# Optimization experiments

Hardware: AMD Instinct MI355X
Metric: run time of the kernel (lower is better)

## Reference

```python
"""Two layers of a hybrid decoder trunk with four parallel token mixers merged by
Griffin-style per-channel sigmoid gates, each layer followed by a SwiGLU FFN.

Per layer (pre-RMSNorm residual block):
  h  = RMSNorm(x)
  z  = h @ W_in   (single combined projection, columns partitioned among all
                   head groups of all mixers plus the four branch gates)
  A: DSA-style sparse attention (lightning indexer -> top-k key gather, QK-norm, NoPE)
  B: multi-scale causal pooling mixer (PoolFormer style, windows 2/4/8/16)
  C: chunked causal spatial-gating MLP (gMLP style, chunks of 128)
  D: stick-breaking attention (strictly causal, log-space cumulative sums)
  each branch -> D_MODEL via its own projection, merged as sum_n sigmoid(g_n) * y_n,
  then one output projection; x = x + merged
  x = x + SwiGLU(RMSNorm(x))

Input x: (BATCH, SEQ, D_MODEL) float32.  Output: (BATCH, SEQ, D_MODEL).
"""
import jax, jax.numpy as jnp
from jax import lax
import numpy as np

D_MODEL = 1024
BATCH = 4
SEQ = 4096
DEPTH = 2

N_BRANCH = 4
MIX_WIDTH = D_MODEL // N_BRANCH
EPS = 1e-6
Q_BLOCK = 128

A_HEAD_DIM = 64
A_HEADS = MIX_WIDTH // A_HEAD_DIM
IDX_HEADS = 8
IDX_DIM = 32
TOPK_MAX = 256

POOL_WINDOWS = (2, 4, 8, 16)
POOL_GROUPS = len(POOL_WINDOWS)
POOL_GROUP_DIM = MIX_WIDTH // POOL_GROUPS

GMLP_CHUNK = 128
GMLP_GROUPS = 4
GMLP_GROUP_DIM = MIX_WIDTH // GMLP_GROUPS

SB_HEAD_DIM = 64
SB_HEADS = MIX_WIDTH // SB_HEAD_DIM

D_FF = ((8 * D_MODEL + 3 * 256 - 1) // (3 * 256)) * 256

SPLIT_SIZES = (
    MIX_WIDTH, MIX_WIDTH, MIX_WIDTH,
    IDX_HEADS * IDX_DIM,
    IDX_DIM,
    IDX_HEADS,
    MIX_WIDTH,
    MIX_WIDTH, MIX_WIDTH,
    MIX_WIDTH, MIX_WIDTH, MIX_WIDTH,
    N_BRANCH * D_MODEL,
)
D_IN = sum(SPLIT_SIZES)


def _split_points():
    return [int(c) for c in np.cumsum(np.array(SPLIT_SIZES))[:-1]]


def rms_norm(x, g):
    xf = x.astype(jnp.float32)
    y = xf * lax.rsqrt(jnp.mean(xf * xf, axis=-1, keepdims=True) + EPS)
    return (y * g.astype(jnp.float32)).astype(x.dtype)


def layer_norm(x, g):
    xf = x.astype(jnp.float32)
    mu = jnp.mean(xf, axis=-1, keepdims=True)
    xc = xf - mu
    y = xc * lax.rsqrt(jnp.mean(xc * xc, axis=-1, keepdims=True) + EPS)
    return (y * g.astype(jnp.float32)).astype(x.dtype)


def sparse_indexed_attention(q, k, v, q_idx, k_idx, w_idx, q_norm, k_norm):
    """q,k,v: (B,S,H,Dh); q_idx: (B,S,HI,DI); k_idx: (B,S,DI); w_idx: (B,S,HI).
    Indexer I[t,s] = sum_h w[t,h] relu(q_idx[t,h].k_idx[s]) over causal s<=t;
    each query keeps the top-k keys (k = min(256, L/4)) and attends over the gathered keys."""
    B, S, H, Dh = q.shape
    topk = min(TOPK_MAX, S // 4)
    q = rms_norm(q, q_norm)
    k = rms_norm(k, k_norm)
    scale = Dh ** -0.5
    n_blocks = S // Q_BLOCK
    s_pos = jnp.arange(S)
    k_idx_f = k_idx.astype(jnp.float32)

    def block(i):
        start = i * Q_BLOCK
        qb = lax.dynamic_slice_in_dim(q, start, Q_BLOCK, axis=1)
        qib = lax.dynamic_slice_in_dim(q_idx, start, Q_BLOCK, axis=1).astype(jnp.float32)
        wb = lax.dynamic_slice_in_dim(w_idx, start, Q_BLOCK, axis=1).astype(jnp.float32)
        t_pos = start + jnp.arange(Q_BLOCK)
        head_scores = jax.nn.relu(jnp.einsum('bthd,bsd->bths', qib, k_idx_f))
        idx_score = jnp.einsum('bth,bths->bts', wb, head_scores)
        causal = s_pos[None, :] <= t_pos[:, None]
        idx_score = jnp.where(causal[None], idx_score, -jnp.inf)
        _, sel = lax.top_k(idx_score, topk)
        valid = sel <= t_pos[None, :, None]
        k_sel = jax.vmap(lambda kk, ii: kk[ii])(k, sel)
        v_sel = jax.vmap(lambda vv, ii: vv[ii])(v, sel)
        logits = jnp.einsum('bthd,btkhd->bhtk', qb, k_sel).astype(jnp.float32) * scale
        logits = jnp.where(valid[:, None], logits, -jnp.inf)
        p = jax.nn.softmax(logits, axis=-1).astype(v.dtype)
        return jnp.einsum('bhtk,btkhd->bthd', p, v_sel)

    out = lax.map(block, jnp.arange(n_blocks))
    return out.transpose(1, 0, 2, 3, 4).reshape(B, S, H * Dh)


def multiscale_pool(p, w_grp, scale):
    """p: (B,S,MIX_WIDTH). Group g: causal trailing mean over POOL_WINDOWS[g]
    positions (clipped at the sequence start) minus the token, per-group linear map,
    per-channel scale."""
    B, S, _ = p.shape
    pg = p.reshape(B, S, POOL_GROUPS, POOL_GROUP_DIM).astype(jnp.float32)
    csum = jnp.pad(jnp.cumsum(pg, axis=1), ((0, 0), (1, 0), (0, 0), (0, 0)))
    pos = jnp.arange(S)
    means = []
    for g, w in enumerate(POOL_WINDOWS):
        lo_idx = jnp.maximum(pos + 1 - w, 0)
        cnt = jnp.minimum(pos + 1, w).astype(jnp.float32)
        means.append((csum[:, 1:, g] - csum[:, lo_idx, g]) / cnt[None, :, None])
    pooled = jnp.stack(means, axis=2) - pg
    y = jnp.einsum('bsgc,gcd->bsgd', pooled, w_grp.astype(jnp.float32))
    return (y.reshape(B, S, MIX_WIDTH) * scale.astype(jnp.float32)).astype(p.dtype)


def chunked_spatial_gating(u, v, ln_g, w_s, b_s):
    """u, v: (B,S,MIX_WIDTH). Within chunks of GMLP_CHUNK positions:
    u * (tril(W_s[g]) @ LN(v)_g + b_g) per head group g."""
    B, S, _ = v.shape
    v = layer_norm(v, ln_g)
    vg = v.reshape(B, S // GMLP_CHUNK, GMLP_CHUNK, GMLP_GROUPS, GMLP_GROUP_DIM)
    mask = jnp.tril(jnp.ones((GMLP_CHUNK, GMLP_CHUNK), dtype=w_s.dtype))
    mixed = jnp.einsum('gts,bnsgd->bntgd', w_s * mask[None], vg)
    mixed = mixed + b_s.T[None, None, :, :, None]
    return u * mixed.reshape(B, S, MIX_WIDTH)


def stick_breaking_attention(q, k, v):
    """q,k,v: (B,S,H,Dh). A[t,s] = beta_ts * prod_{s<j<t}(1 - beta_tj), s < t,
    beta = sigmoid(q.k / sqrt(Dh)), computed in log space with reverse cumulative sums."""
    B, S, H, Dh = q.shape
    scale = Dh ** -0.5
    n_blocks = S // Q_BLOCK
    s_pos = jnp.arange(S)

    def block(i):
        start = i * Q_BLOCK
        qb = lax.dynamic_slice_in_dim(q, start, Q_BLOCK, axis=1)
        t_pos = start + jnp.arange(Q_BLOCK)
        z = jnp.einsum('bthd,bshd->bhts', qb, k).astype(jnp.float32) * scale
        strict = (s_pos[None, :] < t_pos[:, None])[None, None]
        log_1m = jnp.where(strict, jax.nn.log_sigmoid(-z), 0.0)
        tail = lax.cumsum(log_1m, axis=3, reverse=True) - log_1m
        a = jnp.where(strict, jnp.exp(jax.nn.log_sigmoid(z) + tail), 0.0)
        return jnp.einsum('bhts,bshd->bthd', a.astype(v.dtype), v)

    out = lax.map(block, jnp.arange(n_blocks))
    return out.transpose(1, 0, 2, 3, 4).reshape(B, S, H * Dh)


def hybrid_mixer(h, w_in, q_norm, k_norm, pool_w, pool_scale,
                 gm_norm, gm_ws, gm_b, w_branch, w_out):
    B, S, _ = h.shape
    z = h @ w_in
    (aq, ak, av, iq, ik, iw, pin, gu, gv, sq, sk, sv, gl) = jnp.split(z, _split_points(), axis=-1)
    o_a = sparse_indexed_attention(
        aq.reshape(B, S, A_HEADS, A_HEAD_DIM), ak.reshape(B, S, A_HEADS, A_HEAD_DIM),
        av.reshape(B, S, A_HEADS, A_HEAD_DIM), iq.reshape(B, S, IDX_HEADS, IDX_DIM),
        ik, iw, q_norm, k_norm)
    o_b = multiscale_pool(pin, pool_w, pool_scale)
    o_c = chunked_spatial_gating(jax.nn.gelu(gu), jax.nn.gelu(gv), gm_norm, gm_ws, gm_b)
    o_d = stick_breaking_attention(
        sq.reshape(B, S, SB_HEADS, SB_HEAD_DIM), sk.reshape(B, S, SB_HEADS, SB_HEAD_DIM),
        sv.reshape(B, S, SB_HEADS, SB_HEAD_DIM))
    o = jnp.stack([o_a, o_b, o_c, o_d], axis=2)
    proj = jnp.einsum('bsnw,nwd->bsnd', o, w_branch)
    gate = jax.nn.sigmoid(gl.astype(jnp.float32)).reshape(B, S, N_BRANCH, D_MODEL)
    merged = jnp.sum(gate.astype(proj.dtype) * proj, axis=2)
    return merged @ w_out


def swiglu_ffn(h, w_gate, w_up, w_down):
    return (jax.nn.silu(h @ w_gate) * (h @ w_up)) @ w_down


def setup_inputs(seed: int = 0) -> dict:
    key = jax.random.key(seed)
    ks = jax.random.split(key, 17)
    f32 = jnp.float32

    def nrm(k, shape, s):
        return jax.random.normal(k, shape, f32) * s

    return {
        "x": nrm(ks[0], (BATCH, SEQ, D_MODEL), 1.0),
        "mix_norm": 1.0 + nrm(ks[1], (DEPTH, D_MODEL), 0.05),
        "w_in": nrm(ks[2], (DEPTH, D_MODEL, D_IN), D_MODEL ** -0.5),
        "attn_q_norm": 1.0 + nrm(ks[3], (DEPTH, A_HEAD_DIM), 0.05),
        "attn_k_norm": 1.0 + nrm(ks[4], (DEPTH, A_HEAD_DIM), 0.05),
        "pool_w": nrm(ks[5], (DEPTH, POOL_GROUPS, POOL_GROUP_DIM, POOL_GROUP_DIM), POOL_GROUP_DIM ** -0.5),
        "pool_scale": 1.0 + nrm(ks[6], (DEPTH, MIX_WIDTH), 0.05),
        "gmlp_norm": 1.0 + nrm(ks[7], (DEPTH, MIX_WIDTH), 0.05),
        "gmlp_w_s": nrm(ks[8], (DEPTH, GMLP_GROUPS, GMLP_CHUNK, GMLP_CHUNK), GMLP_CHUNK ** -0.5),
        "gmlp_b": 1.0 + nrm(ks[9], (DEPTH, GMLP_GROUPS, GMLP_CHUNK), 0.1),
        "w_branch": nrm(ks[10], (DEPTH, N_BRANCH, MIX_WIDTH, D_MODEL), MIX_WIDTH ** -0.5),
        "w_out": nrm(ks[11], (DEPTH, D_MODEL, D_MODEL), D_MODEL ** -0.5),
        "ffn_norm": 1.0 + nrm(ks[12], (DEPTH, D_MODEL), 0.05),
        "w_ffn_gate": nrm(ks[13], (DEPTH, D_MODEL, D_FF), D_MODEL ** -0.5),
        "w_ffn_up": nrm(ks[14], (DEPTH, D_MODEL, D_FF), D_MODEL ** -0.5),
        "w_ffn_down": nrm(ks[15], (DEPTH, D_FF, D_MODEL), D_FF ** -0.5),
    }


def reference(x, mix_norm, w_in, attn_q_norm, attn_k_norm, pool_w, pool_scale,
              gmlp_norm, gmlp_w_s, gmlp_b, w_branch, w_out, ffn_norm,
              w_ffn_gate, w_ffn_up, w_ffn_down):
    for l in range(DEPTH):
        h = rms_norm(x, mix_norm[l])
        x = x + hybrid_mixer(h, w_in[l], attn_q_norm[l], attn_k_norm[l], pool_w[l],
                             pool_scale[l], gmlp_norm[l], gmlp_w_s[l], gmlp_b[l],
                             w_branch[l], w_out[l])
        h = rms_norm(x, ffn_norm[l])
        x = x + swiglu_ffn(h, w_ffn_gate[l], w_ffn_up[l], w_ffn_down[l])
    return x
```

## Files before the change

kernel.hip:

```cpp
#include <hip/hip_runtime.h>
#include <hip/hip_cooperative_groups.h>
#include <cstdio>
#include <cstdint>
namespace pg8 {
#define PG8_LAS __attribute__((address_space(3)))
typedef unsigned short bf16_t;
typedef short bf16x8 __attribute__((ext_vector_type(8)));
typedef float f32x4 __attribute__((ext_vector_type(4)));
typedef unsigned u32x4 __attribute__((ext_vector_type(4)));
constexpr int BM = 256, BK = 64, HALF = 128, HTB = HALF * BK * 2  , STAGE_BYTES = 8 * HTB, NXCD = 8, WGM = 8;

__host__ __device__ __forceinline__ int lds_byte(int r, int c) { const int st = (r >> 4) * 2 + (c >> 5), rr = r & 15, cc = c & 31, ob = rr * 64 + cc * 2; return st * 1024 + (ob ^ (((ob >> 9) & 1) << 5)); }
__host__ __device__ __forceinline__ void stage_rc(int b, int& R, int& C) { const int st = b / 1024, sb = b % 1024, swz = sb ^ (((sb >> 9) & 1) << 5); R = (st >> 1) * 16 + swz / 64; C = (st & 1) * 32 + (swz % 64) / 2; }
__host__ __device__ __forceinline__ int perm32(int rho) { const int n = rho >> 4, i = rho & 15; return 8 * (i >> 2) + 4 * n + (i & 3); }

struct Unit { int pm, pn; };
struct Gemm { const bf16_t* A; const bf16_t* Bt; int M, N, K; };

struct StaticOrder {
    int nM, nN, nwg, G, c;
    __host__ __device__ void init(int M, int N, int G_, int c_) { nM = M / BM; nN = N / BM; nwg = nM * nN; G = G_; c = c_; }
    __host__ __device__ bool next(int i, Unit& u) const {
        const long L = (long)i * G + c; if (L >= nwg) return false;
        int wgid = (int)L; { const int q = nwg / NXCD, r = nwg % NXCD, xcd = wgid % NXCD, off = wgid / NXCD; wgid = (xcd < r ? xcd * (q + 1) : r * (q + 1) + (xcd - r) * q) + off; }
// ... 49 lines not shown
        if (wr == 1) PG8_BAR;
        PG8_WAIT_V(2); PG8_BAR;
        PG8_STAGE(PG8_SB(1, 0), cB + kstep, voffB); PG8_STAGE(PG8_SA(1, 0), cA + kstep, voffA); PG8_STAGE(PG8_SB(1, 1), cB + hstep + kstep, voffB);
        PG8_WAIT_V(6); PG8_BAR;
    } else {
        PG8_STAGE(PG8_SB(0, 0), cB, voffB); PG8_STAGE(PG8_SA(0, 0), cA, voffA); PG8_STAGE(PG8_SB(0, 1), cB + hstep, voffB); PG8_STAGE(PG8_SA(0, 1), cA + hstep, voffA);
        if (wr == 1) PG8_BAR;
        PG8_WAIT_V(4); PG8_BAR;
        PG8_STAGE(PG8_SB(1, 0), cB + kstep, voffB); PG8_STAGE(PG8_SA(1, 0), cA + kstep, voffA); PG8_STAGE(PG8_SB(1, 1), cB + hstep + kstep, voffB);
        PG8_WAIT_V(6); PG8_BAR;
    }
    for (;;) {
        const bool has_next = S.next(ui + 1, nxt);
        const char* nA = has_next ? (const char*)g.A + (size_t)nxt.pm * tstep : cA; const char* nB = has_next ? (const char*)g.Bt + (size_t)nxt.pn * tstep : cB;
        for (int t = 0; t < nt; t += 2) {
            const bool last = (t == nt - 2);
            const char* a1 = cA + (size_t)(t + 1) * kstep;
            const char* a2 = last ? nA : cA + (size_t)(t + 2) * kstep; const char* b2 = last ? nB : cB + (size_t)(t + 2) * kstep;
            const char* a3 = a2 + kstep; const char* b3 = b2 + kstep;
            if (last && has_next) S.a_ready(nxt);
            if constexpr (SP2) {
            PG8_LDB(B0, 0, 0); PG8_LDB(B1, 0, 1); PG8_SCHED; PG8_LDA(At, 0, 0); PG8_STAGE(PG8_SA(1, 1), a1 + hstep, voffA);
            PG8_WAIT_V(8); PG8_WAIT_L(0); PG8_BAR; PG8_MMA(0, 0, At, B0); PG8_MMA(0, 1, At, B1); PG8_BAR; PG8_SCHED;
            PG8_LDA(At, 0, 1); PG8_STAGE(PG8_SB(0, 0), b2, voffB); PG8_STAGE(PG8_SB(0, 1), b2 + hstep, voffB); PG8_STAGE(PG8_SA(0, 0), a2, voffA);
            PG8_WAIT_V(8); PG8_WAIT_L(0); PG8_BAR; PG8_MMA(1, 0, At, B0); PG8_MMA(1, 1, At, B1); PG8_BAR; PG8_SCHED;
            PG8_LDB(B0, 1, 0); PG8_LDB(B1, 1, 1); PG8_SCHED; PG8_LDA(At, 1, 0); PG8_STAGE(PG8_SA(0, 1), a2 + hstep, voffA);
            PG8_WAIT_V(8); PG8_WAIT_L(0); PG8_BAR; PG8_MMA(0, 0, At, B0); PG8_MMA(0, 1, At, B1); PG8_BAR; PG8_SCHED;
            PG8_LDA(At, 1, 1); PG8_STAGE(PG8_SB(1, 0), b3, voffB); PG8_STAGE(PG8_SB(1, 1), b3 + hstep, voffB); PG8_STAGE(PG8_SA(1, 0), a3, voffA);
            PG8_WAIT_V(8); PG8_WAIT_L(0); PG8_BAR; PG8_MMA(1, 0, At, B0); PG8_MMA(1, 1, At, B1); PG8_BAR; PG8_SCHED;
            } else {
// ... 58 lines not shown

constexpr size_t MiB = (size_t)1 << 20;
constexpr size_t WS_WIN = 1 * MiB;
constexpr size_t WS_WB = WS_WIN + (size_t)NINP * 1024 * 2;
constexpr size_t WS_WOUT = WS_WB + 2 * MiB;
constexpr size_t WS_WGU = WS_WOUT + 2 * MiB;
constexpr size_t WS_WD = WS_WGU + 11 * MiB;
constexpr size_t WS_WP = WS_WD + (size_t)1024 * 2816 * 2;
constexpr size_t WS_WS = WS_WP + 32768;
static_assert(WS_WS + 131072 <= 36 * MiB, "weights region");
constexpr size_t WS_XN = 36 * MiB;
constexpr size_t WS_R1 = 68 * MiB;
constexpr size_t WS_G = WS_R1, WS_KA = WS_R1 + 64 * MiB, WS_VTA = WS_KA + 8 * MiB, WS_IQ = WS_VTA + 8 * MiB;
constexpr size_t WS_S = 156 * MiB;
constexpr size_t WS_PIN = WS_S, WS_GU = WS_S + 8 * MiB, WS_GV = WS_S + 16 * MiB, WS_SQ = WS_S + 24 * MiB, WS_SK = WS_S + 32 * MiB,
                 WS_VTS = WS_S + 40 * MiB, WS_QA = WS_S + 48 * MiB, WS_OB = WS_S + 56 * MiB, WS_MASK = 220 * MiB, WS_IK = 228 * MiB, WS_IW = 229 * MiB, WS_OA = 230 * MiB, WS_OC = 238 * MiB, WS_OD = 246 * MiB, WS_END = 254 * MiB;

__device__ __forceinline__ float bf2f(unsigned short v) { return __uint_as_float((unsigned)v << 16); }
__device__ __forceinline__ float bflo(unsigned v) { return __uint_as_float(v << 16); }
__device__ __forceinline__ float bfhi(unsigned v) { return __uint_as_float(v & 0xffff0000u); }
__device__ __forceinline__ unsigned short f2bf(float f) { return (unsigned short)(cvt_pk_bf16(f, 0.f) & 0xffffu); }
__device__ __forceinline__ float sigmoidf_(float x) { return __builtin_amdgcn_rcpf(1.f + __builtin_amdgcn_exp2f(-x * LOG2E)); }
__device__ __forceinline__ float gelu_tanh(float x) { const float u = 0.7978845608028654f * (x + 0.044715f * x * x * x); return x * __builtin_amdgcn_rcpf(1.f + __builtin_amdgcn_exp2f(-2.f * LOG2E * u)); }
__device__ __forceinline__ f32x4 mfma16(bf16x8 a, bf16x8 b, f32x4 c) { return __builtin_amdgcn_mfma_f32_16x16x32_bf16(a, b, c, 0, 0, 0); }
__device__ __forceinline__ bf16x8 mk8(unsigned a, unsigned b, unsigned c, unsigned d) { u32x4 v = {a, b, c, d}; return __builtin_bit_cast(bf16x8, v); }

struct EpiIn {
    static constexpr bool PERM = true, AFTER_DRAIN = false;
    unsigned char* ws; const float *qn, *kn;
    __device__ __forceinline__ void operator()(const f32x4 (&acc)[2][2][4][2], const Unit& u, int wr, int wc, int fr, int fq) const {
        bf16_t* const QA = (bf16_t*)(ws + WS_QA); bf16_t* const KA = (bf16_t*)(ws + WS_KA); bf16_t* const VTA = (bf16_t*)(ws + WS_VTA); bf16_t* const IQ = (bf16_t*)(ws + WS_IQ);
        bf16_t* const PIN = (bf16_t*)(ws + WS_PIN); bf16_t* const GU = (bf16_t*)(ws + WS_GU); bf16_t* const GV = (bf16_t*)(ws + WS_GV); bf16_t* const SQ = (bf16_t*)(ws + WS_SQ);
        bf16_t* const SK = (bf16_t*)(ws + WS_SK); bf16_t* const VTS = (bf16_t*)(ws + WS_VTS); bf16_t* const IK = (bf16_t*)(ws + WS_IK); float* const IW = (float*)(ws + WS_IW); unsigned char* const G = ws + WS_G;
        const int pn = u.pn; const int row0 = u.pm * 256 + wr * 64 + fr; const int cl = wc * 32 + 8 * fq;
        if (pn >= 11) {
            unsigned char* gp = G + (size_t)row0 * 4096 + (pn - 11) * 256 + cl;
#pragma unroll
            for (int ai = 0; ai < 2; ++ai)
#pragma unroll
                for (int m = 0; m < 4; ++m)
#pragma unroll
                    for (int bj = 0; bj < 2; ++bj) {
                        unsigned w2[2];
// ... 71 lines not shown
#pragma unroll
                for (int m = 0; m < 4; ++m) { bf16_t* rp = T + (size_t)(row0 + ai * 128 + m * 16) * 256 + cl;
#pragma unroll
                    for (int bj = 0; bj < 2; ++bj) { f32x4 v0 = acc[ai][bj][m][0] * sc, v1 = acc[ai][bj][m][1] * sc;
                        if (act) {
#pragma unroll
                            for (int i = 0; i < 4; ++i) { v0[i] = gelu_tanh(v0[i]); v1[i] = gelu_tanh(v1[i]); } }
                        u32x4 w; w.x = cvt_pk_bf16(v0[0], v0[1]); w.y = cvt_pk_bf16(v0[2], v0[3]); w.z = cvt_pk_bf16(v1[0], v1[1]); w.w = cvt_pk_bf16(v1[2], v1[3]);
                        *(u32x4*)(rp + bj * 128) = w; }
                }
        }
    }
};

struct EpiMerge {
    static constexpr bool PERM = true, AFTER_DRAIN = false;
    const unsigned char* G; bf16_t* MG; int nb;
    __device__ __forceinline__ void operator()(const f32x4 (&acc)[2][2][4][2], const Unit& u, int wr, int wc, int fr, int fq) const {
        const int row0 = u.pm * 256 + wr * 64 + fr; const int col0 = u.pn * 256 + wc * 32 + 8 * fq;
        const unsigned char* gp0 = G + (size_t)row0 * 4096 + nb * 1024 + col0; bf16_t* mp0 = MG + (size_t)row0 * 1024 + col0;
#pragma unroll
        for (int ai = 0; ai < 2; ++ai)
#pragma unroll
            for (int m = 0; m < 4; ++m) {
#pragma unroll
                for (int bj = 0; bj < 2; ++bj)
#pragma unroll
                    for (int n = 0; n < 2; ++n) {
                        const size_t ro = (size_t)(ai * 128 + m * 16);
                        const unsigned gb = *(const unsigned*)(gp0 + ro * 4096 + bj * 128 + 4 * n);
                        f32x4 v = acc[ai][bj][m][n];
#pragma unroll
                        for (int i = 0; i < 4; ++i) v[i] *= (float)((gb >> (8 * i)) & 255u) * (1.f / 255.f);
                        bf16_t* mp = mp0 + ro * 1024 + bj * 128 + 4 * n;
                        if (nb > 0) { const u32x2 o = *(const u32x2*)mp; v[0] += bflo(o.x); v[1] += bfhi(o.x); v[2] += bflo(o.y); v[3] += bfhi(o.y); }
                        *(u32x2*)mp = (u32x2){cvt_pk_bf16(v[0], v[1]), cvt_pk_bf16(v[2], v[3])};
                    }
                asm volatile("" ::: "memory"); }
    }
};

struct EpiResid {
    static constexpr bool PERM = true, AFTER_DRAIN = false;
    const float* base; float* out;
    __device__ __forceinline__ void operator()(const f32x4 (&acc)[2][2][4][2], const Unit& u, int wr, int wc, int fr, int fq) const {
        const int row0 = u.pm * 256 + wr * 64 + fr; const int col0 = u.pn * 256 + wc * 32 + 8 * fq;
#pragma unroll
        for (int ai = 0; ai < 2; ++ai)
#pragma unroll
            for (int m = 0; m < 4; ++m) { const size_t off = (size_t)(row0 + ai * 128 + m * 16) * 1024 + col0;
#pragma unroll
                for (int bj = 0; bj < 2; ++bj) { const f32x4 b0 = *(const f32x4*)(base + off + bj * 128), b1 = *(const f32x4*)(base + off + bj * 128 + 4);
                    *(f32x4*)(out + off + bj * 128) = b0 + acc[ai][bj][m][0]; *(f32x4*)(out + off + bj * 128 + 4) = b1 + acc[ai][bj][m][1]; }
                asm volatile("" ::: "memory"); }
    }
};

struct EpiSwiGLU {
    static constexpr bool PERM = true, AFTER_DRAIN = false;
    bf16_t* ACT;
    __device__ __forceinline__ void operator()(const f32x4 (&acc)[2][2][4][2], const Unit& u, int wr, int wc, int fr, int fq) const {
        const int row0 = u.pm * 256 + wr * 64 + fr; const int f0 = u.pn * 128 + wc * 32 + 8 * fq;
#pragma unroll
        for (int ai = 0; ai < 2; ++ai)
#pragma unroll
            for (int m = 0; m < 4; ++m) { f32x4 r[2];
#pragma unroll
                for (int n = 0; n < 2; ++n) { const f32x4 g = acc[ai][0][m][n], up = acc[ai][1][m][n];
#pragma unroll
                    for (int i = 0; i < 4; ++i) r[n][i] = g[i] * sigmoidf_(g[i]) * up[i]; }
                u32x4 w; w.x = cvt_pk_bf16(r[0][0], r[0][1]); w.y = cvt_pk_bf16(r[0][2], r[0][3]); w.z = cvt_pk_bf16(r[1][0], r[1][1]); w.w = cvt_pk_bf16(r[1][2], r[1][3]);
                *(u32x4*)(ACT + (size_t)(row0 + ai * 128 + m * 16) * DFF + f0) = w; }
    }
};
// ... 42 lines not shown
__device__ __forceinline__ void convert_weights(const Ptrs& P, unsigned char* ws, LAS float* scr, int gw, int ngw, int lane, int gtid, int ngt) {
    bf16_t* WinT = (bf16_t*)(ws + WS_WIN); bf16_t* WbT = (bf16_t*)(ws + WS_WB); bf16_t* WoutT = (bf16_t*)(ws + WS_WOUT); bf16_t* WguT = (bf16_t*)(ws + WS_WGU);
    bf16_t* WdT = (bf16_t*)(ws + WS_WD); bf16_t* WpT = (bf16_t*)(ws + WS_WP); bf16_t* Wtril = (bf16_t*)(ws + WS_WS);
    constexpr int I_A = 216 * 16, I_B = 512, I_C = 512, I_D = 176 * 16, I_E = 32 * 44, I_F = 8, NIT = I_A + I_B + I_C + I_D + I_E + I_F;
    for (int it = gw; it < NIT; it += ngw) {
        int r = it;
        if (r < I_A) { const int rb = r >> 4, kb = r & 15, tile = rb >> 3, sub = rb & 7; int col0, nv = 32;
            if (tile <= 1) col0 = tile * 256 + (sub & 3) * 64 + (sub >> 2) * 32;
            else if (tile == 2) col0 = 512 + sub * 32;
            else if (tile == 3) col0 = 768 + sub * 32;
            else if (tile <= 9) col0 = 1064 + (tile - 4) * 256 + sub * 32;
            else if (tile == 10) { col0 = sub == 0 ? 1024 : 1056; nv = sub == 0 ? 32 : (sub == 1 ? 8 : 0); }
            else col0 = 2600 + (tile - 11) * 256 + sub * 32;
            cvt_item(P.w_in, DIN, col0, nv, 1024, WinT, rb * 32, kb, scr, lane); continue; }
        r -= I_A;
        if (r < I_B) { const int n = r >> 7, q = r & 127, rb = q >> 2, kb = q & 3;
            cvt_item(P.w_branch + (size_t)n * 256 * 1024, 1024, rb * 32, 32, 256, WbT + (size_t)n * 1024 * 256, rb * 32, kb, scr, lane); continue; }
        r -= I_B;
        if (r < I_C) { const int rb = r >> 4, kb = r & 15; cvt_item(P.w_out, 1024, rb * 32, 32, 1024, WoutT, rb * 32, kb, scr, lane); continue; }
        r -= I_C;
        if (r < I_D) { const int rb = r >> 4, kb = r & 15, tile = rb >> 3, sub = rb & 7;
            cvt_item((sub >> 2) ? P.w_up : P.w_gate, DFF, tile * 128 + (sub & 3) * 32, 32, 1024, WguT, rb * 32, kb, scr, lane); continue; }
        r -= I_D;
        if (r < I_E) { const int rb = r / 44, kb = r % 44; cvt_item(P.w_down, 1024, rb * 32, 32, DFF, WdT, rb * 32, kb, scr, lane); continue; }
        r -= I_E;
        { const int gp = r >> 1, rb = r & 1; cvt_item(P.pool_w + gp * 4096, 64, rb * 32, 32, 64, WpT + gp * 4096, rb * 32, 0, scr, lane); }
    }
    for (int e = gtid; e < 4 * 128 * 128; e += ngt) { const int s = e & 127, t = (e >> 7) & 127; Wtril[e] = (s <= t) ? f2bf(P.gm_ws[e]) : (unsigned short)0; }
}

__device__ __forceinline__ unsigned mono_key(float s) { const unsigned b = __float_as_uint(s); return b ^ ((unsigned)((int)b >> 31) | 0x80000000u); }

// ... 157 lines not shown
                    const bf16x8 pf = mk8(cvt_pk_bf16(p0[0], p0[1]), cvt_pk_bf16(p0[2], p0[3]), cvt_pk_bf16(p1[0], p1[1]), cvt_pk_bf16(p1[2], p1[3]));
#pragma unroll
                    for (int d = 0; d < 4; ++d) { const bf16_t* vr = vb_ + (d * 16 + q) * 72 + p * 32 + 4 * g;
                        const u32x2 lo = *(const u32x2*)vr, hi = *(const u32x2*)(vr + 16);
                        o[d] = mfma16(mk8(lo.x, lo.y, hi.x, hi.y), pf, o[d]); }
                }
            }
            if (more) { *(u32x4*)(Kt + (buf ^ 1) * 64 * 72 + srow * 72 + sch * 8) = kreg; *(u32x4*)(Vt + (buf ^ 1) * 64 * 72 + srow * 72 + sch * 8) = vreg; }
            __syncthreads();
            mcur = mnext;
        }
        lsum += __shfl_xor(lsum, 16); lsum += __shfl_xor(lsum, 32);
        const float inv = 1.f / lsum;
#pragma unroll
        for (int d = 0; d < 4; ++d) { const f32x4 v = o[d] * inv;
            *(u32x2*)(OA + (size_t)(row0 + q) * 256 + h * 64 + d * 16 + 4 * g) = (u32x2){cvt_pk_bf16(v[0], v[1]), cvt_pk_bf16(v[2], v[3])}; }
    }
}

__device__ __forceinline__ void phase_b(const bf16_t* PIN, const bf16_t* WpT, const float* pscale, bf16_t* OB, int gw, int ngw, int lane) {
    const int q = lane & 15, g4 = lane >> 4;
    for (int L = gw; L < 4096; L += ngw) {
        const int gp = L & 3, tg = L >> 2; const int row = tg * 16 + q; const int t = row & (SEQ - 1);
        const int win = 2 << gp; const int cnt = (t + 1 < win) ? t + 1 : win; const float inv = 1.f / (float)cnt;
        f32x4 acc[4];
#pragma unroll
        for (int d = 0; d < 4; ++d) acc[d] = (f32x4){0.f, 0.f, 0.f, 0.f};
#pragma unroll
        for (int ch = 0; ch < 2; ++ch) {
            const bf16_t* p = PIN + (size_t)row * 256 + gp * 64 + ch * 32 + 8 * g4;
            const u32x4 ov = *(const u32x4*)p;
            float own[8], sum[8];
            own[0] = bflo(ov.x); own[1] = bfhi(ov.x); own[2] = bflo(ov.y); own[3] = bfhi(ov.y); own[4] = bflo(ov.z); own[5] = bfhi(ov.z); own[6] = bflo(ov.w); own[7] = bfhi(ov.w);
#pragma unroll
            for (int k = 0; k < 8; ++k) sum[k] = own[k];
            for (int i = 1; i < win; ++i) {
                if (i <= t) { const u32x4 v = *(const u32x4*)(p - (size_t)i * 256);
                    sum[0] += bflo(v.x); sum[1] += bfhi(v.x); sum[2] += bflo(v.y); sum[3] += bfhi(v.y); sum[4] += bflo(v.z); sum[5] += bfhi(v.z); sum[6] += bflo(v.w); sum[7] += bfhi(v.w); }
            }
            float pl[8];
#pragma unroll
            for (int k = 0; k < 8; ++k) pl[k] = sum[k] * inv - own[k];
            const bf16x8 bfr = mk8(cvt_pk_bf16(pl[0], pl[1]), cvt_pk_bf16(pl[2], pl[3]), cvt_pk_bf16(pl[4], pl[5]), cvt_pk_bf16(pl[6], pl[7]));
#pragma unroll
            for (int d = 0; d < 4; ++d) { const bf16x8 afr = *(const bf16x8*)(WpT + gp * 4096 + (d * 16 + q) * 64 + ch * 32 + 8 * g4); acc[d] = mfma16(afr, bfr, acc[d]); }
        }
#pragma unroll
        for (int d = 0; d < 4; ++d) { const int d0 = d * 16 + 4 * g4; const f32x4 sc = *(const f32x4*)(pscale + gp * 64 + d0); const f32x4 v = acc[d] * sc;
            *(u32x2*)(OB + (size_t)row * 256 + gp * 64 + d0) = (u32x2){cvt_pk_bf16(v[0], v[1]), cvt_pk_bf16(v[2], v[3])}; }
    }
}

__device__ __forceinline__ void phase_c(unsigned char* lds, const bf16_t* GV, const bf16_t* GU, bf16_t* OC, const float* gamma, const bf16_t* Wtril, const float* gbias, int tid, int bid, int G) {
    bf16_t* LT = (bf16_t*)lds;
    const int lane = tid & 63, w = __builtin_amdgcn_readfirstlane(tid >> 6), q = lane & 15, g4 = lane >> 4;
    for (int L = bid; L < 512; L += G) {
        const int gp = L & 3, chk = L >> 2; const int R0 = chk * 128;
        {
            const int row = tid >> 2, part = tid & 3;
            const bf16_t* src = GV + (size_t)(R0 + row) * 256 + part * 64;
            float x[64];
#pragma unroll
            for (int k8 = 0; k8 < 8; ++k8) { const u32x4 v = *(const u32x4*)(src + 8 * k8);
                x[8 * k8 + 0] = bflo(v.x); x[8 * k8 + 1] = bfhi(v.x); x[8 * k8 + 2] = bflo(v.y); x[8 * k8 + 3] = bfhi(v.y); x[8 * k8 + 4] = bflo(v.z); x[8 * k8 + 5] = bfhi(v.z); x[8 * k8 + 6] = bflo(v.w); x[8 * k8 + 7] = bfhi(v.w); }
// ... 16 lines not shown
        __syncthreads();
        {
            f32x4 acc[4];
#pragma unroll
            for (int d = 0; d < 4; ++d) acc[d] = (f32x4){0.f, 0.f, 0.f, 0.f};
            const int t = 16 * w + q; const int nsb = ((16 * w + 15) >> 5) + 1;
            for (int sb = 0; sb < nsb; ++sb) {
                const bf16x8 bfr = *(const bf16x8*)(Wtril + ((size_t)gp * 128 + t) * 128 + sb * 32 + 8 * g4);
#pragma unroll
                for (int d = 0; d < 4; ++d) { const bf16x8 afr = *(const bf16x8*)(LT + (d * 16 + q) * 136 + sb * 32 + 8 * g4); acc[d] = mfma16(afr, bfr, acc[d]); }
            }
            const float bias = gbias[gp * 128 + t];
#pragma unroll
            for (int d = 0; d < 4; ++d) { const size_t eo = (size_t)(R0 + t) * 256 + gp * 64 + d * 16 + 4 * g4; const u32x2 uu = *(const u32x2*)(GU + eo);
                const float r0 = bflo(uu.x) * (acc[d][0] + bias), r1 = bfhi(uu.x) * (acc[d][1] + bias), r2 = bflo(uu.y) * (acc[d][2] + bias), r3 = bfhi(uu.y) * (acc[d][3] + bias);
                *(u32x2*)(OC + eo) = (u32x2){cvt_pk_bf16(r0, r1), cvt_pk_bf16(r2, r3)}; }
        }
        __syncthreads();
    }
}

__device__ __forceinline__ void sb_tile(const f32x4 z, int kbase, int tq, int g, float& carry, float (&a)[4]) {
    float lm[4]; bool msk[4];
#pragma unroll
    for (int j = 0; j < 4; ++j) { msk[j] = (kbase + 4 * g + j) >= tq;
        const float e = __builtin_amdgcn_exp2f(-fabsf(z[j]) * LOG2E); const float sp = fmaxf(z[j], 0.f) + __builtin_amdgcn_logf(1.f + e) * LN2;
        lm[j] = msk[j] ? 0.f : -sp; }
    const float suf2 = lm[3], suf1 = lm[3] + lm[2], suf0 = suf1 + lm[1]; const float T = suf0 + lm[0];
    const float x16 = __shfl_xor(T, 16); const float Pp = T + x16; const float Qq = __shfl_xor(Pp, 32);
    const float Sg = ((g & 1) ? 0.f : x16) + ((g & 2) ? 0.f : Qq);
    const float base = carry + Sg;
// ... 26 lines not shown
                for (int j = 0; j < 4; ++j) a1[j] = 0.f;
            }
            {
                const bf16_t* kr = SK + (size_t)(b * SEQ + kt0 * 16 + q) * 256 + h * 64 + 8 * g;
                f32x4 z = mfma16(*(const bf16x8*)kr, qf[0], (f32x4){0.f, 0.f, 0.f, 0.f}); z = mfma16(*(const bf16x8*)(kr + 32), qf[1], z);
                sb_tile(z, kt0 * 16, tq, g, carry, a0);
            }
            const bf16x8 pf = mk8(cvt_pk_bf16(a0[0], a0[1]), cvt_pk_bf16(a0[2], a0[3]), cvt_pk_bf16(a1[0], a1[1]), cvt_pk_bf16(a1[2], a1[3]));
#pragma unroll
            for (int d = 0; d < 4; ++d) { const bf16_t* vr = VTS + (size_t)(b * 256 + h * 64 + d * 16 + q) * SEQ + kt0 * 16 + 4 * g;
                const u32x2 lo = *(const u32x2*)vr, hi = *(const u32x2*)(vr + 16);
                o[d] = mfma16(mk8(lo.x, lo.y, hi.x, hi.y), pf, o[d]); }
            if (__all(carry < -104.f)) break;
        }
#pragma unroll
        for (int d = 0; d < 4; ++d) *(u32x2*)(OD + (size_t)(row0 + q) * 256 + h * 64 + d * 16 + 4 * g) = (u32x2){cvt_pk_bf16(o[d][0], o[d][1]), cvt_pk_bf16(o[d][2], o[d][3])};
    }
}

#define XB_TMO      128
#define XB_XCNT(j)  (256  + 64 * (j))
#define XB_XSUB(j)  (1280 + 64 * (j))
#define XB_XGEN(j)  (2304 + 64 * (j))
#define XB_TOP      3328
#define XB_TOPGEN   3392
#define XCD_BAR_WORDS 3456
#define XB_SPIN_CAP (1u << 18)

__device__ __forceinline__ unsigned xb_ld(unsigned* p)              { return __hip_atomic_load(p, __ATOMIC_RELAXED, __HIP_MEMORY_SCOPE_AGENT); }
__device__ __forceinline__ unsigned xb_add(unsigned* p, unsigned v) { return __hip_atomic_fetch_add(p, v, __ATOMIC_RELAXED, __HIP_MEMORY_SCOPE_AGENT); }
__device__ __forceinline__ unsigned xb_xcc_id() { return (unsigned)__builtin_amdgcn_s_getreg((3 << 11) | 20) & 0xFu; }
// ... 71 lines not shown
#ifndef REP_MG
#define REP_MG 1
#endif
#ifndef REP_UP
#define REP_UP 1
#endif
#ifndef REP_WO
#define REP_WO 1
#endif
#ifndef REP_N2
#define REP_N2 1
#endif
#ifndef REP_DN
#define REP_DN 1
#endif
#ifndef REP_SYNC
#define REP_SYNC 1
#endif
#define GSYNC() do { _Pragma("unroll 1") for (int r_ = 0; r_ < REP_SYNC; ++r_) xcd_barrier(bar); } while (0)
#define REPEAT(n) _Pragma("unroll 1") for (int rep_ = 0; rep_ < (n); ++rep_)
struct Args { const float* in[16]; float* out; unsigned char* ws; };
constexpr int LDS_BYTES = 147456;
__device__ __forceinline__ unsigned char* opq(unsigned char* p) { asm volatile("" : "+s"(p)); return p; }
__device__ __forceinline__ int opq_tid() { int t = threadIdx.x; asm volatile("" : "+v"(t)); return t; }
#define WSB(T, off) ((T*)(ws + (off)))
constexpr int PTAB_OFF = 147456 - 512, BST_OFF = 147456 - 64;
__device__ __forceinline__ void* ldp(PG8_LAS unsigned char* ldsl, int i) {
    unsigned off = PTAB_OFF + 8 * i; asm volatile("" : "+v"(off));
    const unsigned long long v = *(volatile LAS unsigned long long*)(ldsl + off);
    const unsigned lo = __builtin_amdgcn_readfirstlane((unsigned)v), hi = __builtin_amdgcn_readfirstlane((unsigned)(v >> 32));
// ... 37 lines not shown
            pg8::Gemm g{WSB(bf16_t, WS_XN), WSB(bf16_t, WS_WIN), M_, NINP, DM}; pg8::StaticOrder S; S.init(M_, NINP, G, bid);
            EpiIn E{ws, INP(3) + l * 64, INP(4) + l * 64};
#ifndef NO_G1
            pg8::gemm_phase<EpiIn, pg8::StaticOrder, true, true>(ldsl, g, S, E);
#endif
        }
        GSYNC();
        REPEAT(REP_A1) {
            PHASE_VARS
#ifndef NO_A1
            phase_a1(lds, WSB(bf16_t, WS_IQ), WSB(bf16_t, WS_IK), WSB(float, WS_IW), WSB(unsigned short, WS_MASK), tid, bid, G);
#endif
            __syncthreads();
        }
        REPEAT(REP_BCD) {
        {
            PHASE_VARS
#ifndef NO_C
            phase_c(lds, WSB(bf16_t, WS_GV), WSB(bf16_t, WS_GU), WSB(bf16_t, WS_OC), INP(7) + l * 256, WSB(bf16_t, WS_WS), INP(9) + l * 4 * 128, tid, bid, G);
#endif
        }
        {
            PHASE_VARS
#ifndef NO_B
            phase_b(WSB(bf16_t, WS_PIN), WSB(bf16_t, WS_WP), INP(6) + l * 256, WSB(bf16_t, WS_OB), gw, ngw, lane);
#endif
        }
        {
            PHASE_VARS
#ifndef NO_D
            phase_d(WSB(bf16_t, WS_SQ), WSB(bf16_t, WS_OD), WSB(bf16_t, WS_SK), WSB(bf16_t, WS_VTS), gw, ngw, lane);
#endif
        }
        }
        GSYNC();
        REPEAT(REP_A2) {
            PHASE_VARS
#ifndef NO_A2
            phase_a2(lds, WSB(bf16_t, WS_QA), WSB(bf16_t, WS_OA), WSB(bf16_t, WS_KA), WSB(bf16_t, WS_VTA), WSB(unsigned short, WS_MASK), INP(3) + l * 64, INP(4) + l * 64, tid, bid, G);
#endif
        }
        GSYNC();
        REPEAT(REP_MG)
#pragma unroll 1
        for (int nb = 0; nb < 4; ++nb) {
            PHASE_VARS
            const bf16_t* A = WSB(bf16_t, nb == 0 ? WS_OA : nb == 1 ? WS_OB : nb == 2 ? WS_OC : WS_OD);
            int Kv = 256; asm volatile("" : "+s"(Kv));
            pg8::Gemm g{A, WSB(bf16_t, WS_WB) + (size_t)nb * 1024 * 256, M_, DM, Kv}; pg8::StaticOrder S; S.init(M_, DM, G, bid);
            EpiMerge E{ws + WS_G, WSB(bf16_t, WS_XN), nb};
#ifndef NO_G2
            pg8::gemm_phase<EpiMerge, pg8::StaticOrder, true, true>(ldsl, g, S, E);
#endif
            __syncthreads();
        }
        GSYNC();
        REPEAT(REP_WO) {
            PHASE_VARS
            pg8::Gemm g{WSB(bf16_t, WS_XN), WSB(bf16_t, WS_WOUT), M_, DM, DM}; pg8::StaticOrder S; S.init(M_, DM, G, bid);
            EpiResid E{l == 0 ? INP(0) : OUTP, rep_ == REP_WO - 1 ? OUTP : WSB(float, WS_S)};
#ifndef NO_G3
            pg8::gemm_phase<EpiResid, pg8::StaticOrder, true, true>(ldsl, g, S, E);
#endif
        }
        GSYNC();
        REPEAT(REP_N2) {
            PHASE_VARS
            rmsnorm_rows(OUTP, INP(12) + l * DM, WSB(bf16_t, WS_XN), gw, ngw, lane);
        }
// ... 44 lines not shown
```

Measured before the change: 2.179 ms.

## Fuse four branch projections into one K=1024 GEMM with in-loop gate rescaling

Branch outputs A/B/C/D are now written into one concatenated buffer of width 1024, and the four separate K=256 merge GEMMs (each doing a read-modify-write of the bf16 merge buffer) become a single K=1024 GEMM. Per-branch sigmoid gates are applied by rescaling the accumulator by the ratio of consecutive quantized gates at each 256-wide K boundary, with the final gate applied in the epilogue. This removes three GEMM launches' worth of pipeline fill/drain and the bf16 accumulate round-trips, at the cost of extra gate loads in the main loop and clamping quantized gates to at least 1/255. Phase B is also regrouped and unrolled with predicated loads into registers.

After: 2.081 ms. -4.5%, faster.

```diff
diff --git a/kernel.hip b/kernel.hip
--- a/kernel.hip
+++ b/kernel.hip
@@ -87,6 +87,7 @@
         const bool has_next = S.next(ui + 1, nxt);
         const char* nA = has_next ? (const char*)g.A + (size_t)nxt.pm * tstep : cA; const char* nB = has_next ? (const char*)g.Bt + (size_t)nxt.pn * tstep : cB;
         for (int t = 0; t < nt; t += 2) {
+            if constexpr (Epi::HOOK) { if (t != 0 && (t & 3) == 0) E.hook(acc, cur, (t >> 2) - 1, wr, wc, fr, fq); }
             const bool last = (t == nt - 2);
             const char* a1 = cA + (size_t)(t + 1) * kstep;
             const char* a2 = last ? nA : cA + (size_t)(t + 2) * kstep; const char* b2 = last ? nB : cB + (size_t)(t + 2) * kstep;
@@ -175,7 +176,7 @@
 constexpr size_t WS_G = WS_R1, WS_KA = WS_R1 + 64 * MiB, WS_VTA = WS_KA + 8 * MiB, WS_IQ = WS_VTA + 8 * MiB;
 constexpr size_t WS_S = 156 * MiB;
 constexpr size_t WS_PIN = WS_S, WS_GU = WS_S + 8 * MiB, WS_GV = WS_S + 16 * MiB, WS_SQ = WS_S + 24 * MiB, WS_SK = WS_S + 32 * MiB,
-                 WS_VTS = WS_S + 40 * MiB, WS_QA = WS_S + 48 * MiB, WS_OB = WS_S + 56 * MiB, WS_MASK = 220 * MiB, WS_IK = 228 * MiB, WS_IW = 229 * MiB, WS_OA = 230 * MiB, WS_OC = 238 * MiB, WS_OD = 246 * MiB, WS_END = 254 * MiB;
+                 WS_VTS = WS_S + 40 * MiB, WS_QA = WS_S + 48 * MiB, WS_MASK = WS_S + 56 * MiB, WS_IK = 220 * MiB, WS_IW = 221 * MiB, WS_OCAT = 222 * MiB  , WS_END = 254 * MiB;
 
 __device__ __forceinline__ float bf2f(unsigned short v) { return __uint_as_float((unsigned)v << 16); }
 __device__ __forceinline__ float bflo(unsigned v) { return __uint_as_float(v << 16); }
@@ -187,7 +188,7 @@
 __device__ __forceinline__ bf16x8 mk8(unsigned a, unsigned b, unsigned c, unsigned d) { u32x4 v = {a, b, c, d}; return __builtin_bit_cast(bf16x8, v); }
 
 struct EpiIn {
-    static constexpr bool PERM = true, AFTER_DRAIN = false;
+    static constexpr bool PERM = true, AFTER_DRAIN = false, HOOK = false;
     unsigned char* ws; const float *qn, *kn;
     __device__ __forceinline__ void operator()(const f32x4 (&acc)[2][2][4][2], const Unit& u, int wr, int wc, int fr, int fq) const {
         bf16_t* const QA = (bf16_t*)(ws + WS_QA); bf16_t* const KA = (bf16_t*)(ws + WS_KA); bf16_t* const VTA = (bf16_t*)(ws + WS_VTA); bf16_t* const IQ = (bf16_t*)(ws + WS_IQ);
@@ -289,34 +290,47 @@
 };
 
 struct EpiMerge {
-    static constexpr bool PERM = true, AFTER_DRAIN = false;
-    const unsigned char* G; bf16_t* MG; int nb;
+    static constexpr bool PERM = true, AFTER_DRAIN = false, HOOK = true;
+    const unsigned char* G; bf16_t* MG;
+    __device__ __forceinline__ void hook(f32x4 (&acc)[2][2][4][2], const Unit& u, int s, int wr, int wc, int fr, int fq) const {
+        const int row0 = u.pm * 256 + wr * 64 + fr; const int col0 = u.pn * 256 + wc * 32 + 8 * fq;
+        const unsigned char* gp0 = G + (size_t)row0 * 4096 + s * 1024 + col0;
+#pragma unroll
+        for (int ai = 0; ai < 2; ++ai)
+#pragma unroll
+            for (int m = 0; m < 4; ++m) {
+#pragma unroll
+                for (int bj = 0; bj < 2; ++bj) { const unsigned char* gp = gp0 + (size_t)(ai * 128 + m * 16) * 4096 + bj * 128;
+                    const u32x2 ga = *(const u32x2*)gp, gb = *(const u32x2*)(gp + 1024);
+#pragma unroll
+                    for (int i = 0; i < 4; ++i) {
+                        const float a0 = fmaxf((float)((ga.x >> (8 * i)) & 255u), 1.f), b0 = fmaxf((float)((gb.x >> (8 * i)) & 255u), 1.f);
+                        const float a1 = fmaxf((float)((ga.y >> (8 * i)) & 255u), 1.f), b1 = fmaxf((float)((gb.y >> (8 * i)) & 255u), 1.f);
+                        acc[ai][bj][m][0][i] *= a0 * __builtin_amdgcn_rcpf(b0); acc[ai][bj][m][1][i] *= a1 * __builtin_amdgcn_rcpf(b1); }
+                }
+                asm volatile("" ::: "memory"); }
+    }
     __device__ __forceinline__ void operator()(const f32x4 (&acc)[2][2][4][2], const Unit& u, int wr, int wc, int fr, int fq) const {
         const int row0 = u.pm * 256 + wr * 64 + fr; const int col0 = u.pn * 256 + wc * 32 + 8 * fq;
-        const unsigned char* gp0 = G + (size_t)row0 * 4096 + nb * 1024 + col0; bf16_t* mp0 = MG + (size_t)row0 * 1024 + col0;
+        const unsigned char* gp0 = G + (size_t)row0 * 4096 + 3 * 1024 + col0; bf16_t* mp0 = MG + (size_t)row0 * 1024 + col0;
 #pragma unroll
         for (int ai = 0; ai < 2; ++ai)
 #pragma unroll
             for (int m = 0; m < 4; ++m) {
 #pragma unroll
-                for (int bj = 0; bj < 2; ++bj)
-#pragma unroll
-                    for (int n = 0; n < 2; ++n) {
-                        const size_t ro = (size_t)(ai * 128 + m * 16);
-                        const unsigned gb = *(const unsigned*)(gp0 + ro * 4096 + bj * 128 + 4 * n);
-                        f32x4 v = acc[ai][bj][m][n];
-#pragma unroll
-                        for (int i = 0; i < 4; ++i) v[i] *= (float)((gb >> (8 * i)) & 255u) * (1.f / 255.f);
-                        bf16_t* mp = mp0 + ro * 1024 + bj * 128 + 4 * n;
-                        if (nb > 0) { const u32x2 o = *(const u32x2*)mp; v[0] += bflo(o.x); v[1] += bfhi(o.x); v[2] += bflo(o.y); v[3] += bfhi(o.y); }
-                        *(u32x2*)mp = (u32x2){cvt_pk_bf16(v[0], v[1]), cvt_pk_bf16(v[2], v[3])};
-                    }
+                for (int bj = 0; bj < 2; ++bj) { const size_t ro = (size_t)(ai * 128 + m * 16);
+                    const u32x2 gb = *(const u32x2*)(gp0 + ro * 4096 + bj * 128);
+                    f32x4 v0 = acc[ai][bj][m][0], v1 = acc[ai][bj][m][1];
+#pragma unroll
+                    for (int i = 0; i < 4; ++i) { v0[i] *= fmaxf((float)((gb.x >> (8 * i)) & 255u), 1.f) * (1.f / 255.f); v1[i] *= fmaxf((float)((gb.y >> (8 * i)) & 255u), 1.f) * (1.f / 255.f); }
+                    u32x4 w; w.x = cvt_pk_bf16(v0[0], v0[1]); w.y = cvt_pk_bf16(v0[2], v0[3]); w.z = cvt_pk_bf16(v1[0], v1[1]); w.w = cvt_pk_bf16(v1[2], v1[3]);
+                    *(u32x4*)(mp0 + ro * 1024 + bj * 128) = w; }
                 asm volatile("" ::: "memory"); }
     }
 };
 
 struct EpiResid {
-    static constexpr bool PERM = true, AFTER_DRAIN = false;
+    static constexpr bool PERM = true, AFTER_DRAIN = false, HOOK = false;
     const float* base; float* out;
     __device__ __forceinline__ void operator()(const f32x4 (&acc)[2][2][4][2], const Unit& u, int wr, int wc, int fr, int fq) const {
         const int row0 = u.pm * 256 + wr * 64 + fr; const int col0 = u.pn * 256 + wc * 32 + 8 * fq;
@@ -332,7 +346,7 @@
 };
 
 struct EpiSwiGLU {
-    static constexpr bool PERM = true, AFTER_DRAIN = false;
+    static constexpr bool PERM = true, AFTER_DRAIN = false, HOOK = false;
     bf16_t* ACT;
     __device__ __forceinline__ void operator()(const f32x4 (&acc)[2][2][4][2], const Unit& u, int wr, int wc, int fr, int fq) const {
         const int row0 = u.pm * 256 + wr * 64 + fr; const int f0 = u.pn * 128 + wc * 32 + 8 * fq;
@@ -405,8 +419,7 @@
             else col0 = 2600 + (tile - 11) * 256 + sub * 32;
             cvt_item(P.w_in, DIN, col0, nv, 1024, WinT, rb * 32, kb, scr, lane); continue; }
         r -= I_A;
-        if (r < I_B) { const int n = r >> 7, q = r & 127, rb = q >> 2, kb = q & 3;
-            cvt_item(P.w_branch + (size_t)n * 256 * 1024, 1024, rb * 32, 32, 256, WbT + (size_t)n * 1024 * 256, rb * 32, kb, scr, lane); continue; }
+        if (r < I_B) { const int rb = r >> 4, kb = r & 15; cvt_item(P.w_branch, 1024, rb * 32, 32, 1024, WbT, rb * 32, kb, scr, lane); continue; }
         r -= I_B;
         if (r < I_C) { const int rb = r >> 4, kb = r & 15; cvt_item(P.w_out, 1024, rb * 32, 32, 1024, WoutT, rb * 32, kb, scr, lane); continue; }
         r -= I_C;
@@ -594,14 +607,14 @@
         const float inv = 1.f / lsum;
 #pragma unroll
         for (int d = 0; d < 4; ++d) { const f32x4 v = o[d] * inv;
-            *(u32x2*)(OA + (size_t)(row0 + q) * 256 + h * 64 + d * 16 + 4 * g) = (u32x2){cvt_pk_bf16(v[0], v[1]), cvt_pk_bf16(v[2], v[3])}; }
+            *(u32x2*)(OA + (size_t)(row0 + q) * 1024 + h * 64 + d * 16 + 4 * g) = (u32x2){cvt_pk_bf16(v[0], v[1]), cvt_pk_bf16(v[2], v[3])}; }
     }
 }
 
 __device__ __forceinline__ void phase_b(const bf16_t* PIN, const bf16_t* WpT, const float* pscale, bf16_t* OB, int gw, int ngw, int lane) {
     const int q = lane & 15, g4 = lane >> 4;
     for (int L = gw; L < 4096; L += ngw) {
-        const int gp = L & 3, tg = L >> 2; const int row = tg * 16 + q; const int t = row & (SEQ - 1);
+        const int gp = L >> 10, tg = L & 1023; const int row = tg * 16 + q; const int t = row & (SEQ - 1);
         const int win = 2 << gp; const int cnt = (t + 1 < win) ? t + 1 : win; const float inv = 1.f / (float)cnt;
         f32x4 acc[4];
 #pragma unroll
@@ -609,15 +622,16 @@
 #pragma unroll
         for (int ch = 0; ch < 2; ++ch) {
             const bf16_t* p = PIN + (size_t)row * 256 + gp * 64 + ch * 32 + 8 * g4;
-            const u32x4 ov = *(const u32x4*)p;
+            u32x4 wv[16];
+#pragma unroll
+            for (int i = 0; i < 16; ++i) { wv[i] = (u32x4){0u, 0u, 0u, 0u}; if (i < win && i <= t) wv[i] = *(const u32x4*)(p - (size_t)i * 256); }
             float own[8], sum[8];
-            own[0] = bflo(ov.x); own[1] = bfhi(ov.x); own[2] = bflo(ov.y); own[3] = bfhi(ov.y); own[4] = bflo(ov.z); own[5] = bfhi(ov.z); own[6] = bflo(ov.w); own[7] = bfhi(ov.w);
+            own[0] = bflo(wv[0].x); own[1] = bfhi(wv[0].x); own[2] = bflo(wv[0].y); own[3] = bfhi(wv[0].y); own[4] = bflo(wv[0].z); own[5] = bfhi(wv[0].z); own[6] = bflo(wv[0].w); own[7] = bfhi(wv[0].w);
 #pragma unroll
             for (int k = 0; k < 8; ++k) sum[k] = own[k];
-            for (int i = 1; i < win; ++i) {
-                if (i <= t) { const u32x4 v = *(const u32x4*)(p - (size_t)i * 256);
-                    sum[0] += bflo(v.x); sum[1] += bfhi(v.x); sum[2] += bflo(v.y); sum[3] += bfhi(v.y); sum[4] += bflo(v.z); sum[5] += bfhi(v.z); sum[6] += bflo(v.w); sum[7] += bfhi(v.w); }
-            }
+#pragma unroll
+            for (int i = 1; i < 16; ++i) { const u32x4 v = wv[i];
+                sum[0] += bflo(v.x); sum[1] += bfhi(v.x); sum[2] += bflo(v.y); sum[3] += bfhi(v.y); sum[4] += bflo(v.z); sum[5] += bfhi(v.z); sum[6] += bflo(v.w); sum[7] += bfhi(v.w); }
             float pl[8];
 #pragma unroll
             for (int k = 0; k < 8; ++k) pl[k] = sum[k] * inv - own[k];
@@ -627,7 +641,7 @@
         }
 #pragma unroll
         for (int d = 0; d < 4; ++d) { const int d0 = d * 16 + 4 * g4; const f32x4 sc = *(const f32x4*)(pscale + gp * 64 + d0); const f32x4 v = acc[d] * sc;
-            *(u32x2*)(OB + (size_t)row * 256 + gp * 64 + d0) = (u32x2){cvt_pk_bf16(v[0], v[1]), cvt_pk_bf16(v[2], v[3])}; }
+            *(u32x2*)(OB + (size_t)row * 1024 + gp * 64 + d0) = (u32x2){cvt_pk_bf16(v[0], v[1]), cvt_pk_bf16(v[2], v[3])}; }
     }
 }
 
@@ -674,7 +688,7 @@
 #pragma unroll
             for (int d = 0; d < 4; ++d) { const size_t eo = (size_t)(R0 + t) * 256 + gp * 64 + d * 16 + 4 * g4; const u32x2 uu = *(const u32x2*)(GU + eo);
                 const float r0 = bflo(uu.x) * (acc[d][0] + bias), r1 = bfhi(uu.x) * (acc[d][1] + bias), r2 = bflo(uu.y) * (acc[d][2] + bias), r3 = bfhi(uu.y) * (acc[d][3] + bias);
-                *(u32x2*)(OC + eo) = (u32x2){cvt_pk_bf16(r0, r1), cvt_pk_bf16(r2, r3)}; }
+                *(u32x2*)(OC + (size_t)(R0 + t) * 1024 + gp * 64 + d * 16 + 4 * g4) = (u32x2){cvt_pk_bf16(r0, r1), cvt_pk_bf16(r2, r3)}; }
         }
         __syncthreads();
     }
@@ -731,7 +745,7 @@
             if (__all(carry < -104.f)) break;
         }
 #pragma unroll
-        for (int d = 0; d < 4; ++d) *(u32x2*)(OD + (size_t)(row0 + q) * 256 + h * 64 + d * 16 + 4 * g) = (u32x2){cvt_pk_bf16(o[d][0], o[d][1]), cvt_pk_bf16(o[d][2], o[d][3])};
+        for (int d = 0; d < 4; ++d) *(u32x2*)(OD + (size_t)(row0 + q) * 1024 + h * 64 + d * 16 + 4 * g) = (u32x2){cvt_pk_bf16(o[d][0], o[d][1]), cvt_pk_bf16(o[d][2], o[d][3])};
     }
 }
 
@@ -833,6 +847,15 @@
 #ifndef REP_DN
 #define REP_DN 1
 #endif
+#ifndef REP_B
+#define REP_B 1
+#endif
+#ifndef REP_C
+#define REP_C 1
+#endif
+#ifndef REP_D
+#define REP_D 1
+#endif
 #ifndef REP_SYNC
 #define REP_SYNC 1
 #endif
@@ -900,22 +923,22 @@
             __syncthreads();
         }
         REPEAT(REP_BCD) {
-        {
+        REPEAT(REP_C) {
             PHASE_VARS
 #ifndef NO_C
-            phase_c(lds, WSB(bf16_t, WS_GV), WSB(bf16_t, WS_GU), WSB(bf16_t, WS_OC), INP(7) + l * 256, WSB(bf16_t, WS_WS), INP(9) + l * 4 * 128, tid, bid, G);
-#endif
-        }
-        {
+            phase_c(lds, WSB(bf16_t, WS_GV), WSB(bf16_t, WS_GU), WSB(bf16_t, WS_OCAT) + 512, INP(7) + l * 256, WSB(bf16_t, WS_WS), INP(9) + l * 4 * 128, tid, bid, G);
+#endif
+        }
+        REPEAT(REP_B) {
             PHASE_VARS
 #ifndef NO_B
-            phase_b(WSB(bf16_t, WS_PIN), WSB(bf16_t, WS_WP), INP(6) + l * 256, WSB(bf16_t, WS_OB), gw, ngw, lane);
-#endif
-        }
-        {
+            phase_b(WSB(bf16_t, WS_PIN), WSB(bf16_t, WS_WP), INP(6) + l * 256, WSB(bf16_t, WS_OCAT) + 256, gw, ngw, lane);
+#endif
+        }
+        REPEAT(REP_D) {
             PHASE_VARS
 #ifndef NO_D
-            phase_d(WSB(bf16_t, WS_SQ), WSB(bf16_t, WS_OD), WSB(bf16_t, WS_SK), WSB(bf16_t, WS_VTS), gw, ngw, lane);
+            phase_d(WSB(bf16_t, WS_SQ), WSB(bf16_t, WS_OCAT) + 768, WSB(bf16_t, WS_SK), WSB(bf16_t, WS_VTS), gw, ngw, lane);
 #endif
         }
         }
@@ -923,22 +946,17 @@
         REPEAT(REP_A2) {
             PHASE_VARS
 #ifndef NO_A2
-            phase_a2(lds, WSB(bf16_t, WS_QA), WSB(bf16_t, WS_OA), WSB(bf16_t, WS_KA), WSB(bf16_t, WS_VTA), WSB(unsigned short, WS_MASK), INP(3) + l * 64, INP(4) + l * 64, tid, bid, G);
+            phase_a2(lds, WSB(bf16_t, WS_QA), WSB(bf16_t, WS_OCAT), WSB(bf16_t, WS_KA), WSB(bf16_t, WS_VTA), WSB(unsigned short, WS_MASK), INP(3) + l * 64, INP(4) + l * 64, tid, bid, G);
 #endif
         }
         GSYNC();
-        REPEAT(REP_MG)
-#pragma unroll 1
-        for (int nb = 0; nb < 4; ++nb) {
-            PHASE_VARS
-            const bf16_t* A = WSB(bf16_t, nb == 0 ? WS_OA : nb == 1 ? WS_OB : nb == 2 ? WS_OC : WS_OD);
-            int Kv = 256; asm volatile("" : "+s"(Kv));
-            pg8::Gemm g{A, WSB(bf16_t, WS_WB) + (size_t)nb * 1024 * 256, M_, DM, Kv}; pg8::StaticOrder S; S.init(M_, DM, G, bid);
-            EpiMerge E{ws + WS_G, WSB(bf16_t, WS_XN), nb};
+        REPEAT(REP_MG) {
+            PHASE_VARS
+            pg8::Gemm g{WSB(bf16_t, WS_OCAT), WSB(bf16_t, WS_WB), M_, DM, DM}; pg8::StaticOrder S; S.init(M_, DM, G, bid);
+            EpiMerge E{ws + WS_G, WSB(bf16_t, WS_XN)};
 #ifndef NO_G2
             pg8::gemm_phase<EpiMerge, pg8::StaticOrder, true, true>(ldsl, g, S, E);
 #endif
-            __syncthreads();
         }
         GSYNC();
         REPEAT(REP_WO) {
```
